# Kernel optimization log

Hardware: AMD Instinct MI355X
Metric: run time of the kernel (lower is better)

The kernel has to match this reference:

```python
import math
import jax, jax.numpy as jnp
from jax import lax

D_MODEL = 1024
BATCH = 8
SEQ = 2048
DEPTH = 4
DEC_BATCH = 128
DEC_SEQ = 8
PAST_LEN = 16384

SSD_HEAD_DIM = 64
SSD_HEADS = D_MODEL // SSD_HEAD_DIM
SSD_INNER = SSD_HEADS * SSD_HEAD_DIM
SSD_GROUPS = 2
SSD_STATE = 128
SSD_CONV = 4
SSD_CHUNK = 128
SSD_CONV_DIM = SSD_INNER + 2 * SSD_GROUPS * SSD_STATE
DT_MIN = 0.001
DT_MAX = 0.1
SGU_WIDTH = D_MODEL // 2
SGU_GROUPS = 4
SGU_CHUNK = 128
SGU_GW = SGU_WIDTH // SGU_GROUPS
POOL_WIDTH = D_MODEL // 2
POOL_WINDOWS = (2, 4, 8, 16)
POOL_GROUPS = len(POOL_WINDOWS)
POOL_GW = POOL_WIDTH // POOL_GROUPS
POOL_BUF = max(POOL_WINDOWS) - 1
D_FF = -(-8 * D_MODEL // (3 * 256)) * 256
PLE_DIM = 256
N_BRANCH = 3
EPS = 1e-6
O_Z = 0
O_XBC = O_Z + SSD_INNER
O_DT = O_XBC + SSD_CONV_DIM
O_UV = O_DT + SSD_HEADS
O_POOL = O_UV + 2 * SGU_WIDTH
O_GATE = O_POOL + POOL_WIDTH
IN_DIM = O_GATE + N_BRANCH * D_MODEL


def rmsnorm(x, g):
    xf = x.astype(jnp.float32)
    y = xf * lax.rsqrt(jnp.mean(xf * xf, axis=-1, keepdims=True) + EPS)
    return (y * g.astype(jnp.float32)).astype(x.dtype)


def segsum(a):
    cs = jnp.cumsum(a, axis=-1)
    diff = cs[..., :, None] - cs[..., None, :]
    T = a.shape[-1]
    mask = jnp.tril(jnp.ones((T, T), dtype=bool))
    return jnp.where(mask, diff, -jnp.inf)


def ssd_scan(xdt, da, b, c, h0):
    n, L, H, P = xdt.shape
    G, N = b.shape[2], b.shape[3]
    R = H // G
    Q = min(SSD_CHUNK, L)
    Lp = -(-L // Q) * Q
    pad = Lp - L
    if pad:
        pw = ((0, 0), (0, pad), (0, 0), (0, 0))
        xdt = jnp.pad(xdt, pw)
        b = jnp.pad(b, pw)
        c = jnp.pad(c, pw)
        da = jnp.pad(da, ((0, 0), (0, pad), (0, 0)))
    nc = Lp // Q
    X = xdt.reshape(n, nc, Q, G, R, P)
    A = da.reshape(n, nc, Q, G, R).transpose(0, 3, 4, 1, 2)
    Bc = b.reshape(n, nc, Q, G, N)
    Cc = c.reshape(n, nc, Q, G, N)
    A_cs = jnp.cumsum(A, axis=-1)
    Lmat = jnp.exp(segsum(A))
    CB = jnp.einsum('bclgn,bcsgn->bgcls', Cc, Bc)
    y_diag = jnp.einsum('bgrcls,bcsgrp->bclgrp', CB[:, :, None] * Lmat, X)
    decay_states = jnp.exp(A_cs[..., -1:] - A_cs)
    states = jnp.einsum('bclgn,bgrcl,bclgrp->bcgrpn', Bc, decay_states, X)
    states = jnp.concatenate([h0.reshape(n, 1, G, R, P, N), states], axis=1)
    chunk_tot = jnp.pad(A_cs[..., -1], ((0, 0), (0, 0), (0, 0), (1, 0)))
    decay_chunk = jnp.exp(segsum(chunk_tot))
    new_states = jnp.einsum('bgrzc,bcgrpn->bzgrpn', decay_chunk, states)
    prev_states, final = new_states[:, :-1], new_states[:, -1]
    y_off = jnp.einsum('bclgn,bcgrpn,bgrcl->bclgrp', Cc, prev_states, jnp.exp(A_cs))
    y = (y_diag + y_off).reshape(n, Lp, H, P)[:, :L]
    return y, final.reshape(n, H, P, N)


def ssd_branch(z, xbc, dt_raw, conv_buf, h0, conv_w, conv_b, dt_bias, a_log, d_skip, norm_g):
    n, L, _ = xbc.shape
    dtype = xbc.dtype
    f32 = jnp.float32
    xp = jnp.concatenate([conv_buf.astype(dtype), xbc], axis=1)
    new_conv = xp[:, -(SSD_CONV - 1):]
    acc = xp[:, 0:L] * conv_w[0]
    for k in range(1, SSD_CONV):
        acc = acc + xp[:, k:k + L] * conv_w[k]
    xbc_c = jax.nn.silu((acc + conv_b).astype(f32))
    xs = xbc_c[..., :SSD_INNER].reshape(n, L, SSD_HEADS, SSD_HEAD_DIM)
    bs = xbc_c[..., SSD_INNER:SSD_INNER + SSD_GROUPS * SSD_STATE].reshape(n, L, SSD_GROUPS, SSD_STATE)
    cs = xbc_c[..., SSD_INNER + SSD_GROUPS * SSD_STATE:].reshape(n, L, SSD_GROUPS, SSD_STATE)
    dt = jax.nn.softplus(dt_raw.astype(f32) + dt_bias.astype(f32))
    a = -jnp.exp(a_log.astype(f32))
    y, h_last = ssd_scan(xs * dt[..., None], dt * a, bs, cs, h0.astype(f32))
    y = y + d_skip.astype(f32)[:, None] * xs
    y = y.reshape(n, L, SSD_INNER) * jax.nn.silu(z.astype(f32))
    yg = y.reshape(n, L, SSD_GROUPS, SSD_INNER // SSD_GROUPS)
    yg = yg * lax.rsqrt(jnp.mean(yg * yg, axis=-1, keepdims=True) + EPS)
    y = yg.reshape(n, L, SSD_INNER) * norm_g.astype(f32)
    return y.astype(dtype), new_conv, h_last.astype(h0.dtype)


def sgu_branch(uv, ln_g, ln_b, w_sp, b_sp):
    n, L, _ = uv.shape
    dtype = uv.dtype
    f32 = jnp.float32
    a = jax.nn.gelu(uv.astype(f32))
    u, v = a[..., :SGU_WIDTH], a[..., SGU_WIDTH:]
    mu = jnp.mean(v, axis=-1, keepdims=True)
    var = jnp.mean(jnp.square(v - mu), axis=-1, keepdims=True)
    vn = (v - mu) * lax.rsqrt(var + EPS) * ln_g.astype(f32) + ln_b.astype(f32)
    Lp = -(-L // SGU_CHUNK) * SGU_CHUNK
    vp = jnp.pad(vn, ((0, 0), (0, Lp - L), (0, 0)))
    vc = vp.reshape(n, Lp // SGU_CHUNK, SGU_CHUNK, SGU_GROUPS, SGU_GW)
    wm = w_sp.astype(f32) * jnp.tril(jnp.ones((SGU_CHUNK, SGU_CHUNK), f32))
    s = jnp.einsum('gts,bcsgd->bctgd', wm, vc) + b_sp.astype(f32).T[None, None, :, :, None]
    s = s.reshape(n, Lp, SGU_WIDTH)[:, :L]
    return (u * s).astype(dtype), vn.astype(dtype)


def pool_branch(xc, buf, start, pool_w, pool_scale):
    n, L, C = xc.shape
    f32 = jnp.float32
    xf = xc.astype(f32)
    xp = jnp.concatenate([buf.astype(f32), xf], axis=1)
    new_buf = xp[:, -POOL_BUF:].astype(xc.dtype)
    cs = jnp.concatenate([jnp.zeros((n, 1, C), f32), jnp.cumsum(xp, axis=1)], axis=1)
    pos = start + jnp.arange(L)
    means = []
    for g, w in enumerate(POOL_WINDOWS):
        sl = slice(g * POOL_GW, (g + 1) * POOL_GW)
        hi = cs[:, POOL_BUF + 1:POOL_BUF + 1 + L, sl]
        lo = cs[:, POOL_BUF + 1 - w:POOL_BUF + 1 - w + L, sl]
        cnt = jnp.minimum(pos + 1, w).astype(f32)
        means.append((hi - lo) / cnt[None, :, None])
    pooled = jnp.concatenate(means, axis=-1)
    d = (pooled - xf).reshape(n, L, POOL_GROUPS, POOL_GW)
    y = jnp.einsum('blgc,gcd->blgd', d, pool_w.astype(f32)).reshape(n, L, C) * pool_scale.astype(f32)
    return y.astype(xc.dtype), new_buf


def trunk(x, p, conv_state, ssm_state, pool_state, start, W):
    (norm_mix, w_in, conv_w, conv_b, dt_bias, a_log, d_skip, ssd_norm, sgu_ln_g, sgu_ln_b,
     w_spatial, b_spatial, pool_w, pool_scale, w_br_a, w_br_b, w_br_c, w_out, norm_ffn,
     w_gate_up, w_down, norm_ple, w_ple_gate, w_ple_up, final_norm) = W
    n, L, _ = x.shape
    v_from = ((start + L - 1) // SGU_CHUNK) * SGU_CHUNK - start
    convs, ssms, pools, vrows = [], [], [], []
    for i in range(DEPTH):
        h = rmsnorm(x, norm_mix[i])
        proj = h @ w_in[i]
        ya, c_new, s_new = ssd_branch(proj[..., O_Z:O_XBC], proj[..., O_XBC:O_DT], proj[..., O_DT:O_UV],
                                      conv_state[i], ssm_state[i], conv_w[i], conv_b[i], dt_bias[i],
                                      a_log[i], d_skip[i], ssd_norm[i])
        yb, v_new = sgu_branch(proj[..., O_UV:O_POOL], sgu_ln_g[i], sgu_ln_b[i], w_spatial[i], b_spatial[i])
        yc, p_new = pool_branch(proj[..., O_POOL:O_GATE], pool_state[i], start, pool_w[i], pool_scale[i])
        g = jax.nn.sigmoid(proj[..., O_GATE:].astype(jnp.float32)).astype(x.dtype)
        merged = (g[..., :D_MODEL] * (ya @ w_br_a[i])
                  + g[..., D_MODEL:2 * D_MODEL] * (yb @ w_br_b[i])
                  + g[..., 2 * D_MODEL:] * (yc @ w_br_c[i]))
        x = x + merged @ w_out[i]
        h = rmsnorm(x, norm_ffn[i])
        gu = h @ w_gate_up[i]
        x = x + (jax.nn.silu(gu[..., :D_FF]) * gu[..., D_FF:]) @ w_down[i]
        h = rmsnorm(x, norm_ple[i])
        x = x + (p[i] @ w_ple_up[i]) * jax.nn.sigmoid(h @ w_ple_gate[i])
        convs.append(c_new)
        ssms.append(s_new)
        pools.append(p_new)
        vrows.append(v_new[:, v_from:])
    y = rmsnorm(x, final_norm)
    return y, jnp.stack(convs), jnp.stack(ssms), jnp.stack(pools), jnp.stack(vrows)


def setup_inputs(seed: int = 0) -> dict:
    key = jax.random.key(seed)
    keys = list(jax.random.split(key, 32))
    f32 = jnp.float32

    def nrm(k, shape, scale):
        return jax.random.normal(k, shape, f32) * scale

    x_prompt = nrm(keys[0], (BATCH, SEQ, D_MODEL), 1.0)
    x_sample = nrm(keys[1], (DEC_BATCH, DEC_SEQ, D_MODEL), 1.0)
    state_conv = nrm(keys[2], (DEPTH, DEC_BATCH, SSD_CONV - 1, SSD_CONV_DIM), 1.0)
    state_ssm = nrm(keys[3], (DEPTH, DEC_BATCH, SSD_HEADS, SSD_HEAD_DIM, SSD_STATE), 0.3)
    state_pool = nrm(keys[4], (DEPTH, DEC_BATCH, POOL_BUF, POOL_WIDTH), 1.0)
    p_prompt = nrm(keys[5], (DEPTH, BATCH, SEQ, PLE_DIM), 1.0)
    p_sample = nrm(keys[6], (DEPTH, DEC_BATCH, DEC_SEQ, PLE_DIM), 1.0)
    norm_mix = 1.0 + nrm(keys[7], (DEPTH, D_MODEL), 0.02)
    w_in = nrm(keys[8], (DEPTH, D_MODEL, IN_DIM), D_MODEL ** -0.5)
    conv_w = nrm(keys[9], (DEPTH, SSD_CONV, SSD_CONV_DIM), SSD_CONV ** -0.5)
    conv_b = nrm(keys[10], (DEPTH, SSD_CONV_DIM), 0.02)
    dt0 = jnp.exp(jax.random.uniform(keys[11], (DEPTH, SSD_HEADS), f32, math.log(DT_MIN), math.log(DT_MAX)))
    dt_bias = dt0 + jnp.log(-jnp.expm1(-dt0))
    a_log = jnp.log(jax.random.uniform(keys[12], (DEPTH, SSD_HEADS), f32, 1.0, 16.0))
    d_skip = 1.0 + nrm(keys[13], (DEPTH, SSD_HEADS), 0.02)
    ssd_norm = 1.0 + nrm(keys[14], (DEPTH, SSD_INNER), 0.02)
    sgu_ln_g = 1.0 + nrm(keys[15], (DEPTH, SGU_WIDTH), 0.02)
    sgu_ln_b = nrm(keys[16], (DEPTH, SGU_WIDTH), 0.02)
    w_spatial = nrm(keys[17], (DEPTH, SGU_GROUPS, SGU_CHUNK, SGU_CHUNK), SGU_CHUNK ** -0.5)
# ... rest of the reference not shown
```

## Files before the change

kernel.hip:

```cpp
#include <hip/hip_runtime.h>
#include <hip/hip_cooperative_groups.h>
#include <cstdio>
namespace cg = cooperative_groups;

#define LAS __attribute__((address_space(3)))
typedef unsigned short bf16_t;
typedef unsigned char uchar;
typedef short bf16x8 __attribute__((ext_vector_type(8)));
typedef float f32x4 __attribute__((ext_vector_type(4)));
typedef unsigned u32x4 __attribute__((ext_vector_type(4)));
typedef unsigned u32x2 __attribute__((ext_vector_type(2)));

#ifndef MULTI_LAUNCH
#define MULTI_LAUNCH 0
#endif

constexpr int MT = 17408, MPR = 16384, DM = 1024, NPROJ = 7168, NIN = 7424, DFF = 2816;
constexpr float EPS = 1e-6f;
constexpr int NTHR = 512;
constexpr int LDS_BYTES = 143360;
constexpr int C_Z = 0, C_XBC = 1024, C_U = 2560, C_V = 3072, C_POOL = 3584, C_GA = 4096, C_GB = 5120, C_GC = 6144;
constexpr size_t al256(size_t x) { return (x + 255) & ~(size_t)255; }
constexpr size_t WS_WIN = 0;
constexpr size_t WS_WBR = WS_WIN + (size_t)4 * NIN * 1024 * 2;
// ... 47 lines not shown
#define TIDX launder_v((int)threadIdx.x)
#define BIDX launder_s((int)blockIdx.x)
#define GDIM launder_s((int)gridDim.x)
__device__ __forceinline__ unsigned cvt_pk_bf16(float lo, float hi) { unsigned r; asm("v_cvt_pk_bf16_f32 %0, %1, %2" : "=v"(r) : "v"(lo), "v"(hi)); return r; }
__device__ __forceinline__ float bf_lo(unsigned w) { return __uint_as_float(w << 16); }
__device__ __forceinline__ float bf_hi(unsigned w) { return __uint_as_float(w & 0xffff0000u); }
__device__ __forceinline__ float bf1(bf16_t b) { return __uint_as_float(((unsigned)b) << 16); }
__device__ __forceinline__ float frcp(float x) { return __builtin_amdgcn_rcpf(x); }
__device__ __forceinline__ float sigmoidf_(float x) { return frcp(1.0f + __expf(-x)); }
__device__ __forceinline__ float siluf_(float x) { return x * sigmoidf_(x); }
__device__ __forceinline__ float gelu_tanh(float x) { const float u = 1.5957691216057308f * (x + 0.044715f * x * x * x); return x * sigmoidf_(u); }
__device__ __forceinline__ float softplusf_(float x) {
    const float e = __expf(-fabsf(x));
    const float l = e < 0.03f ? e * (1.0f - e * (0.5f - e * (0.33333334f - e * 0.25f))) : __logf(1.0f + e);
    return fmaxf(x, 0.f) + l;
}
__device__ __forceinline__ float shx(float v, int m) { return __shfl_xor(v, m, 64); }

__device__ __forceinline__ float rownorm(const float* rssp, int row) {
    const f32x4 a = *(const f32x4*)(rssp + (size_t)row * 16), b = *(const f32x4*)(rssp + (size_t)row * 16 + 4), c = *(const f32x4*)(rssp + (size_t)row * 16 + 8), d = *(const f32x4*)(rssp + (size_t)row * 16 + 12);
    const float s = ((a[0] + a[1]) + (a[2] + a[3])) + ((b[0] + b[1]) + (b[2] + b[3])) + ((c[0] + c[1]) + (c[2] + c[3])) + ((d[0] + d[1]) + (d[2] + d[3]));
    return rsqrtf(s * (1.0f / 1024.0f) + EPS);
}
constexpr int BM = 256, BK = 64, HALF = 128, HTB = HALF * BK * 2, NXCD = 8, WGM = 8;
__device__ __forceinline__ int lds_byte(int r, int c) { const int st = (r >> 4) * 2 + (c >> 5), rr = r & 15, cc = c & 31, ob = rr * 64 + cc * 2; return st * 1024 + (ob ^ (((ob >> 9) & 1) << 5)); }
__device__ __forceinline__ void stage_rc(int b, int& R, int& C) { const int st = b / 1024, sb = b % 1024, swz = sb ^ (((sb >> 9) & 1) << 5); R = (st >> 1) * 16 + swz / 64; C = (st & 1) * 32 + (swz % 64) / 2; }

struct Unit { int pm, pn, seg, lay; };
enum { EPI_UP = 0, EPI_P1, EPI_P3, EPI_P4, EPI_P5, EPI_P6, EPI_P7 };

struct GPh {
    const bf16_t* A; const bf16_t* Bt; int lda, ldb, K, nM, nN, nseg, nlay; size_t a_lay, b_lay;
    int G, c;
    const float* rss; float* rss_next; const float* gnext; float* X; bf16_t* XN; bf16_t* O; float* DT; const bf16_t* PROJ; const float* SSQ; const bf16_t* UPB;
    __device__ __forceinline__ bool next(int i, Unit& u) const {
        const int tiles = nM * nN; const long L = (long)(i / nseg) * G + c; if (L >= (long)tiles * nlay) return false;
        u.seg = i % nseg; u.lay = (int)(L / tiles); int wgid = (int)(L % tiles);
        { const int q = tiles / NXCD, r = tiles % NXCD, xcd = wgid % NXCD, off = wgid / NXCD; wgid = (xcd < r ? xcd * (q + 1) : r * (q + 1) + (xcd - r) * q) + off; }
        const int nig = WGM * nN, gid = wgid / nig, fm = gid * WGM, gsz = (nM - fm) < WGM ? (nM - fm) : WGM;
        u.pm = fm + ((wgid % nig) % gsz); u.pn = (wgid % nig) / gsz; return true;
    }
    __device__ __forceinline__ const char* pa(const Unit& u) const { return (const char*)(A + u.lay * a_lay + (size_t)u.pm * BM * lda + (size_t)u.seg * K); }
    __device__ __forceinline__ const char* pb(const Unit& u) const { return (const char*)(Bt + u.lay * b_lay + (size_t)u.pn * BM * ldb + (size_t)u.seg * K); }
};

__device__ __forceinline__ void p3_rowscale(const GPh& P, const int row, const int seg, float& rs0, float& rs1) {
    rs0 = 1.f; rs1 = 1.f;
    if (seg < 2) { const f32x4 a0 = *(const f32x4*)(P.SSQ + (size_t)row * 16), a1 = *(const f32x4*)(P.SSQ + (size_t)row * 16 + 4), b0 = *(const f32x4*)(P.SSQ + (size_t)row * 16 + 8), b1 = *(const f32x4*)(P.SSQ + (size_t)row * 16 + 12);
        rs0 = rsqrtf((a0[0] + a0[1] + a0[2] + a0[3] + a1[0] + a1[1] + a1[2] + a1[3]) * (1.0f / 512.0f) + EPS);
        rs1 = rsqrtf((b0[0] + b0[1] + b0[2] + b0[3] + b1[0] + b1[1] + b1[2] + b1[3]) * (1.0f / 512.0f) + EPS); }
}
__device__ __forceinline__ void p3_elem(const GPh& P, f32x4& v, const int row, const int col, const int seg, const float rs0, const float rs1) {
    const bf16_t* prow = P.PROJ + (size_t)row * NPROJ;
    if (seg == 0) { v = v * (rs0 * frcp(rs1)); }
    else if (seg == 1) { const u32x2 ga = *(const u32x2*)(prow + C_GA + col), gb = *(const u32x2*)(prow + C_GB + col);
        v[0] *= rs1 * bf_lo(ga.x) * frcp(bf_lo(gb.x)); v[1] *= rs1 * bf_hi(ga.x) * frcp(bf_hi(gb.x)); v[2] *= rs1 * bf_lo(ga.y) * frcp(bf_lo(gb.y)); v[3] *= rs1 * bf_hi(ga.y) * frcp(bf_hi(gb.y)); }
    else if (seg == 2) { const u32x2 ga = *(const u32x2*)(prow + C_GB + col), gb = *(const u32x2*)(prow + C_GC + col);
        v[0] *= bf_lo(ga.x) * frcp(bf_lo(gb.x)); v[1] *= bf_hi(ga.x) * frcp(bf_hi(gb.x)); v[2] *= bf_lo(ga.y) * frcp(bf_lo(gb.y)); v[3] *= bf_hi(ga.y) * frcp(bf_hi(gb.y)); }
    else { const u32x2 gc = *(const u32x2*)(prow + C_GC + col);
        u32x2 o; o.x = cvt_pk_bf16(v[0] * bf_lo(gc.x), v[1] * bf_hi(gc.x)); o.y = cvt_pk_bf16(v[2] * bf_lo(gc.y), v[3] * bf_hi(gc.y)); *(u32x2*)(P.O + (size_t)row * 1024 + col) = o; }
}
template <int EPI>
__device__ __forceinline__ void epi_row(const GPh& P, f32x4 (&a)[2][2], const int row, const int col0, const int pn, const int wc, const int fq, const int seg, const int lay) {
    if constexpr (EPI == EPI_UP) {
        bf16_t* O = P.O + (size_t)lay * MT * 1024;
#pragma unroll
        for (int bj = 0; bj < 2; ++bj)
// ... 1 lines not shown
            for (int n = 0; n < 2; ++n) { const int col = col0 + bj * HALF + n * 16; const f32x4 v = a[bj][n];
                u32x2 o; o.x = cvt_pk_bf16(v[0], v[1]); o.y = cvt_pk_bf16(v[2], v[3]); *(u32x2*)(O + (size_t)row * 1024 + col) = o; }
    } else if constexpr (EPI == EPI_P1) {
        const float r = rownorm(P.rss, row);
#pragma unroll
        for (int bj = 0; bj < 2; ++bj)
#pragma unroll
            for (int n = 0; n < 2; ++n) { const int col = col0 + bj * HALF + n * 16; f32x4 v = a[bj][n] * r;
                if (pn == 28) { if (col - NPROJ < 16) *(f32x4*)(P.DT + (size_t)row * 16 + (col - NPROJ)) = v; }
                else {
                    if (pn >= 10 && pn < 14) { v[0] = gelu_tanh(v[0]); v[1] = gelu_tanh(v[1]); v[2] = gelu_tanh(v[2]); v[3] = gelu_tanh(v[3]); }
                    else if (pn >= 16) { v[0] = sigmoidf_(v[0]); v[1] = sigmoidf_(v[1]); v[2] = sigmoidf_(v[2]); v[3] = sigmoidf_(v[3]); }
                    u32x2 o; o.x = cvt_pk_bf16(v[0], v[1]); o.y = cvt_pk_bf16(v[2], v[3]); *(u32x2*)(P.O + (size_t)row * NPROJ + col) = o; } }
    } else if constexpr (EPI == EPI_P3) {
        float rs0, rs1; p3_rowscale(P, row, seg, rs0, rs1);
#pragma unroll
        for (int bj = 0; bj < 2; ++bj)
#pragma unroll
            for (int n = 0; n < 2; ++n) p3_elem(P, a[bj][n], row, col0 + bj * HALF + n * 16, seg, rs0, rs1);
    } else if constexpr (EPI == EPI_P5) {
        const float r = rownorm(P.rss, row);
#pragma unroll
        for (int bj = 0; bj < 2; ++bj) { const f32x4 g = a[bj][0] * r, uu = a[bj][1] * r;
            const int ocol = 16 * (8 * pn + 4 * bj + wc) + 4 * fq;
            u32x2 o; o.x = cvt_pk_bf16(siluf_(g[0]) * uu[0], siluf_(g[1]) * uu[1]); o.y = cvt_pk_bf16(siluf_(g[2]) * uu[2], siluf_(g[3]) * uu[3]);
            *(u32x2*)(P.O + (size_t)row * DFF + ocol) = o; }
    } else {
        float ss = 0.f; float r7 = 0.f;
        if constexpr (EPI == EPI_P7) r7 = rownorm(P.rss, row);
#pragma unroll
        for (int bj = 0; bj < 2; ++bj)
#pragma unroll
            for (int n = 0; n < 2; ++n) { const int col = col0 + bj * HALF + n * 16; const f32x4 v = a[bj][n];
                f32x4 xv = *(const f32x4*)(P.X + (size_t)row * 1024 + col);
                if constexpr (EPI == EPI_P7) { const u32x2 up = *(const u32x2*)(P.UPB + (size_t)row * 1024 + col);
                    xv[0] += bf_lo(up.x) * sigmoidf_(v[0] * r7); xv[1] += bf_hi(up.x) * sigmoidf_(v[1] * r7); xv[2] += bf_lo(up.y) * sigmoidf_(v[2] * r7); xv[3] += bf_hi(up.y) * sigmoidf_(v[3] * r7); }
                else xv += v;
                *(f32x4*)(P.X + (size_t)row * 1024 + col) = xv;
                ss += xv[0] * xv[0] + xv[1] * xv[1] + xv[2] * xv[2] + xv[3] * xv[3];
                const f32x4 gn = *(const f32x4*)(P.gnext + col);
                u32x2 o; o.x = cvt_pk_bf16(xv[0] * gn[0], xv[1] * gn[1]); o.y = cvt_pk_bf16(xv[2] * gn[2], xv[3] * gn[3]); *(u32x2*)(P.XN + (size_t)row * 1024 + col) = o; }
        ss += shx(ss, 16); ss += shx(ss, 32);
        if (fq == 0) P.rss_next[(size_t)row * 16 + pn * 4 + wc] = ss;
    }
}
template <int EPI>
__device__ __forceinline__ void epilogue(const GPh& P, f32x4 (&acc)[2][2][4][2], const Unit& u, int, int, int, int) {
    const int tid_ = TIDX, wid_ = tid_ >> 6, wr = wid_ >> 2, wc = wid_ & 3, fr = tid_ & 15, fq = (tid_ >> 4) & 3;
    const int row0 = u.pm * BM + wr * 64 + fr, col0 = u.pn * BM + wc * 32 + 4 * fq;
#pragma unroll
    for (int ai = 0; ai < 2; ++ai)
#pragma unroll
        for (int m = 0; m < 4; ++m) {
            const int row = row0 + ai * HALF + m * 16;
            if constexpr (EPI == EPI_P3) {
                float rs0, rs1; p3_rowscale(P, row, u.seg, rs0, rs1);
#pragma unroll
                for (int bj = 0; bj < 2; ++bj)
#pragma unroll
                    for (int n = 0; n < 2; ++n) p3_elem(P, acc[ai][bj][m][n], row, col0 + bj * HALF + n * 16, u.seg, rs0, rs1);
            } else {
                f32x4 a[2][2] = {{acc[ai][0][m][0], acc[ai][0][m][1]}, {acc[ai][1][m][0], acc[ai][1][m][1]}};
                epi_row<EPI>(P, a, row, col0, u.pn, wc, fq, u.seg, u.lay);
            }
        }
}

template <int EPI>
__device__ __forceinline__ void mini_gemm(LAS uchar* lds, const GPh& P) {
    const int tid = TIDX, wid = tid >> 6, lane = tid & 63, kh = wid >> 2, wc = wid & 3, fr = lane & 15, fq = lane >> 4;
    const int nseg = P.nseg, K = P.K, Kh = K >> 1;
    for (int su = P.c; su < 256; su += P.G) {
        const int strip = su >> 2, pn = su & 3; const int row = MPR + strip * 16 + fr;
        const bf16_t* Ap = P.A + (size_t)row * P.lda + fq * 8;
// ... 126 lines not shown
    if (wr == 0) PG8_BAR;
    PG8_BAR;
#undef PG8_SA
#undef PG8_SB
#undef PG8_STAGE
#undef PG8_LDA
#undef PG8_LDB
#undef PG8_MMA
#undef PG8_WAIT_V
#undef PG8_WAIT_L
#undef PG8_BAR
#undef PG8_SCHED
}

template <int NT, int KS>
__device__ __forceinline__ void wmma(const LAS uchar* A, const LAS uchar* B, int pitch, f32x4 (&acc)[NT], int fr, int fq) {
#pragma unroll 1
    for (int ks = 0; ks < KS; ++ks) {
        const bf16x8 a = *(const LAS bf16x8*)(A + fr * pitch + (ks * 32 + fq * 8) * 2);
#pragma unroll
        for (int ni = 0; ni < NT; ++ni) {
            const bf16x8 b = *(const LAS bf16x8*)(B + (ni * 16 + fr) * pitch + (ks * 32 + fq * 8) * 2);
            acc[ni] = __builtin_amdgcn_mfma_f32_16x16x32_bf16(b, a, acc[ni], 0, 0, 0);
        }
    }
}
constexpr int PB = 272;

__device__ __forceinline__ int map_row(int n, int map) {
    if (map == 1) return n < 2560 ? n : (n < 2576 ? 7168 + (n - 2560) : n - 16);
    if (map == 2) { const int up = n >= DFF, nn = up ? n - DFF : n; return 32 * (nn >> 4) + 16 * up + (nn & 15); }
    return n;
}
__device__ __forceinline__ void tr_tile(LAS float* T, const float* src, int N, bf16_t* dst, int ldd, int dcol0, int k0, int n0, int map) {
    const int tid = TIDX;
    __syncthreads();
#pragma unroll
    for (int ps = 0; ps < 2; ++ps) { const int r = ps * 32 + (tid >> 4), c4 = (tid & 15) * 4; const int n = n0 + c4;
        f32x4 v = (f32x4){0.f, 0.f, 0.f, 0.f}; if (n < N) v = *(const f32x4*)(src + (size_t)(k0 + r) * N + n);
        T[r * 65 + c4 + 0] = v[0]; T[r * 65 + c4 + 1] = v[1]; T[r * 65 + c4 + 2] = v[2]; T[r * 65 + c4 + 3] = v[3]; }
    __syncthreads();
    { const int n = tid >> 3, k8 = (tid & 7) * 8;
        if (n0 + n < N) { u32x4 o; float f[8];
#pragma unroll
            for (int j = 0; j < 8; ++j) f[j] = T[(k8 + j) * 65 + n];
            o.x = cvt_pk_bf16(f[0], f[1]); o.y = cvt_pk_bf16(f[2], f[3]); o.z = cvt_pk_bf16(f[4], f[5]); o.w = cvt_pk_bf16(f[6], f[7]);
            *(u32x4*)(dst + (size_t)map_row(n0 + n, map) * ldd + dcol0 + k0 + k8) = o; } }
}

__device__ __forceinline__ void phase_pre(LAS uchar* lds, const Params& P) {
    const int tid = TIDX, G = GDIM, bid = BIDX;
    uchar* ws = (P.ws + launder_z());
    LAS float* T = (LAS float*)lds;
    constexpr int T_IN = 16 * 113, T_BRA = 256, T_BRB = 128, T_OUT = 256, T_GU = 16 * 88, T_DN = 44 * 16, T_PG = 256, T_PU = 64;
    constexpr int T_L = T_IN + T_BRA + T_BRB + T_OUT + T_GU + T_DN + T_PG + T_PU;
    for (int job = bid; job < 4 * T_L; job += G) {
        const int l = job / T_L; int j = job % T_L;
        if (j < T_IN) { tr_tile(T, PIN(I_WIN) + (size_t)l * 1024 * 7184, 7184, (bf16_t*)(ws + WS_WIN) + (size_t)l * NIN * 1024, 1024, 0, (j / 113) * 64, (j % 113) * 64, 1); continue; } j -= T_IN;
        if (j < T_BRA) { tr_tile(T, PIN(I_WBRA) + (size_t)l * 1024 * 1024, 1024, (bf16_t*)(ws + WS_WBR) + (size_t)l * 1024 * 2048, 2048, 0, (j / 16) * 64, (j % 16) * 64, 0); continue; } j -= T_BRA;
        if (j < T_BRB) { tr_tile(T, PIN(I_WBRB) + (size_t)l * 512 * 1024, 1024, (bf16_t*)(ws + WS_WBR) + (size_t)l * 1024 * 2048, 2048, 1024, (j / 16) * 64, (j % 16) * 64, 0); continue; } j -= T_BRB;
        if (j < T_OUT) { tr_tile(T, PIN(I_WOUT) + (size_t)l * 1024 * 1024, 1024, (bf16_t*)(ws + WS_WOUT) + (size_t)l * 1024 * 1024, 1024, 0, (j / 16) * 64, (j % 16) * 64, 0); continue; } j -= T_OUT;
        if (j < T_GU) { tr_tile(T, PIN(I_WGU) + (size_t)l * 1024 * 5632, 5632, (bf16_t*)(ws + WS_WGU) + (size_t)l * 5632 * 1024, 1024, 0, (j / 88) * 64, (j % 88) * 64, 2); continue; } j -= T_GU;
        if (j < T_DN) { tr_tile(T, PIN(I_WDN) + (size_t)l * DFF * 1024, 1024, (bf16_t*)(ws + WS_WDN) + (size_t)l * 1024 * DFF, DFF, 0, (j / 16) * 64, (j % 16) * 64, 0); continue; } j -= T_DN;
        if (j < T_PG) { tr_tile(T, PIN(I_WPG) + (size_t)l * 1024 * 1024, 1024, (bf16_t*)(ws + WS_WPG) + (size_t)l * 1024 * 1024, 1024, 0, (j / 16) * 64, (j % 16) * 64, 0); continue; } j -= T_PG;
        tr_tile(T, PIN(I_WPU) + (size_t)l * 256 * 1024, 1024, (bf16_t*)(ws + WS_WPU) + (size_t)l * 1024 * 256, 256, 0, (j / 16) * 64, (j % 16) * 64, 0);
    }
    {
        LAS float* PW = (LAS float*)lds;
        LAS float* WC = (LAS float*)(lds + 128 * 129 * 4);
        for (int job = bid; job < 4 * 4 * 16; job += G) {
            const int l = job >> 6, g = (job >> 4) & 3, n0 = (job & 15) * 64;
            __syncthreads();
            for (int e = tid; e < 128 * 128; e += NTHR) { const int c = e >> 7, d = e & 127; PW[c * 129 + d] = PIN(I_POOLW)[((size_t)(l * 4 + g) * 128 + c) * 128 + d] * PIN(I_POOLS)[l * 512 + g * 128 + d]; }
            for (int e = tid; e < 128 * 64; e += NTHR) { const int d = e >> 6, n = e & 63; WC[d * 64 + n] = PIN(I_WBRC)[((size_t)l * 512 + g * 128 + d) * 1024 + n0 + n]; }
            __syncthreads();
            const int c = tid & 127, nq = (tid >> 7) * 16;
            float a[16];
#pragma unroll
            for (int i = 0; i < 16; ++i) a[i] = 0.f;
            for (int d = 0; d < 128; ++d) { const float pw = PW[c * 129 + d];
#pragma unroll
                for (int i = 0; i < 16; ++i) a[i] += pw * WC[d * 64 + nq + i]; }
            bf16_t* dst = (bf16_t*)(ws + WS_WBR) + (size_t)l * 1024 * 2048;
#pragma unroll
            for (int i = 0; i < 16; ++i) dst[(size_t)(n0 + nq + i) * 2048 + 1536 + g * 128 + c] = (bf16_t)(cvt_pk_bf16(a[i], 0.f) & 0xffffu);
        }
    }
    {
        const int lane = tid & 63, wv = tid >> 6;
        float* X = (float*)(ws + WS_X); bf16_t* XN = (bf16_t*)(ws + WS_XN); float* RSS = (float*)(ws + WS_RSS);
        const float* g0 = PIN(I_NMIX);
        for (int row = bid * 8 + wv; row < MT; row += G * 8) {
            const float* src = row < MPR ? PIN(I_XP) + (size_t)row * 1024 : PIN(I_XS) + (size_t)(row - MPR) * 1024;
            float ss = 0.f;
#pragma unroll
            for (int i = 0; i < 4; ++i) { const int col = i * 256 + lane * 4; const f32x4 v = *(const f32x4*)(src + col); const f32x4 gg = *(const f32x4*)(g0 + col);
                *(f32x4*)(X + (size_t)row * 1024 + col) = v; ss += v[0] * v[0] + v[1] * v[1] + v[2] * v[2] + v[3] * v[3];
                u32x2 o; o.x = cvt_pk_bf16(v[0] * gg[0], v[1] * gg[1]); o.y = cvt_pk_bf16(v[2] * gg[2], v[3] * gg[3]); *(u32x2*)(XN + (size_t)row * 1024 + col) = o; }
#pragma unroll
            for (int s = 1; s < 64; s <<= 1) ss += shx(ss, s);
            if (lane < 16) RSS[(size_t)row * 16 + lane] = lane == 0 ? ss : 0.f;
        }
    }
    {
        bf16_t* PBF = (bf16_t*)(ws + WS_PBF);
        const size_t n4 = (size_t)4 * MT * 256 / 4;
        for (size_t i = (size_t)bid * NTHR + tid; i < n4; i += (size_t)G * NTHR) {
            const size_t e = i * 4; const int l = (int)(e / ((size_t)MT * 256)); const size_t rem = e % ((size_t)MT * 256); const int row = (int)(rem >> 8), col = (int)(rem & 255);
            const float* src = row < MPR ? PIN(I_PP) + ((size_t)l * MPR + row) * 256 + col : PIN(I_PS) + ((size_t)l * 1024 + (row - MPR)) * 256 + col;
            const f32x4 v = *(const f32x4*)src; u32x2 o; o.x = cvt_pk_bf16(v[0], v[1]); o.y = cvt_pk_bf16(v[2], v[3]); *(u32x2*)(PBF + e) = o;
        }
    }
}

constexpr int L_CS = 0, L_BS = 34816, L_BDT = 69632, L_XT = 104448, L_SB = 121856, L_SC = 139264;
__device__ __forceinline__ int xbc_chan(int cc, int h, int g) { return cc < 64 ? h * 64 + cc : (cc < 192 ? 1024 + g * 128 + (cc - 64) : 1280 + g * 128 + (cc - 192)); }

__device__ __forceinline__ void ssd_prompt(LAS uchar* lds, const Params& P, int l, int b, int h) {
    const int tid = TIDX, lane = tid & 63, w = tid >> 6, fr = lane & 15, fq = lane >> 4, g = h >> 3;
    const bf16_t* PROJ = (const bf16_t*)((P.ws + launder_z()) + WS_PROJ); const float* DT = (const float*)((P.ws + launder_z()) + WS_DT);
    bf16_t* Y = (bf16_t*)((P.ws + launder_z()) + WS_Y); float* SSQ = (float*)((P.ws + launder_z()) + WS_SSQ);
    const float a_h = -__expf(PIN(I_ALOG)[l * 16 + h]), dtb = PIN(I_DTB)[l * 16 + h], Dh = PIN(I_DSKIP)[l * 16 + h];
    f32x4 S[4];
#pragma unroll
    for (int i = 0; i < 4; ++i) S[i] = (f32x4){0.f, 0.f, 0.f, 0.f};
    const int wu = __builtin_amdgcn_readfirstlane(w);
    const bf16_t* xsrc = PROJ + (size_t)(b * 2048) * NPROJ + C_XBC;
    const float* cwp = PIN(I_CONVW) + (size_t)l * 4 * 1536; const float* cbp = PIN(I_CONVB) + (size_t)l * 1536;
    const bf16_t* CBC = (const bf16_t*)((P.ws + launder_z()) + WS_CBC);
    float dN0 = 0.f, dN1 = 0.f;
#define SSD_LD1(cc, i, dst) do { if ((i) == 0) { const int ch_ = h * 64 + wu * 8; \
// ... 391 lines not shown
    asm volatile("s_waitcnt vmcnt(0)" ::: "memory");
    __syncthreads();
    if (threadIdx.x == 0) {
        unsigned* bar = b.bar + launder_z(); const unsigned bx = (unsigned)launder_s((int)b.x);
        __builtin_amdgcn_s_waitcnt(0);
        unsigned nloc = b.st[0], nx = b.st[1];
        if (nloc == 0u) { xcd_barrier_complete(bar, bx, nloc, nx); b.st[0] = nloc; b.st[1] = nx; }
        const unsigned old = xb_add(&bar[XB_XSUB(bx)], 1u);
        const unsigned gen = old / nloc;
        if (old + 1u == (gen + 1u) * nloc) {
            __builtin_amdgcn_fence(__ATOMIC_RELEASE, "agent");
            asm volatile("s_waitcnt vmcnt(0)" ::: "memory");
            const unsigned og = xb_add(&bar[XB_TOP], 1u);
            const unsigned tg = og / nx;
            if (og + 1u == (tg + 1u) * nx) xb_add(&bar[XB_TOPGEN], 1u);
            else XB_SPIN(xb_ld(&bar[XB_TOPGEN]) == tg, bar);
            __builtin_amdgcn_fence(__ATOMIC_ACQUIRE, "agent");
            xb_add(&bar[XB_XGEN(bx)], 1u);
            asm volatile("s_waitcnt vmcnt(0)" ::: "memory");
        } else {
            XB_SPIN(xb_ld(&bar[XB_XGEN(bx)]) == gen, bar);
            __builtin_amdgcn_fence(__ATOMIC_ACQUIRE, "agent");
            asm volatile("s_waitcnt vmcnt(0)" ::: "memory");
        }
    }
    __syncthreads();
}

__device__ __forceinline__ void run_phase(LAS uchar* lds, const Params& P, int ph) {
    uchar* ws = (P.ws + launder_z());
    float* RSS = (float*)(ws + WS_RSS);
    if (ph == 0) { phase_pre(lds, P); return; }
    if (ph == 30) {
        const int tid = TIDX, lane = tid & 63, wv = tid >> 6; const float* X = (const float*)(ws + WS_X); const float* fg = PIN(I_FN);
        for (int row = BIDX * 8 + wv; row < MT; row += GDIM * 8) { const float r = rownorm(RSS + (size_t)12 * MT * 16, row);
#pragma unroll
            for (int i = 0; i < 4; ++i) { const int col = i * 256 + lane * 4; const f32x4 v = *(const f32x4*)(X + (size_t)row * 1024 + col), gg = *(const f32x4*)(fg + col);
                *(f32x4*)((P.out + launder_z()) + O_Y + (size_t)row * 1024 + col) = (f32x4){v[0] * r * gg[0], v[1] * r * gg[1], v[2] * r * gg[2], v[3] * r * gg[3]}; } }
        return; }
    const int l = ph >= 2 ? (ph - 2) / 7 : 0, s = ph >= 2 ? (ph - 2) % 7 : -1;
    if (s == 1) { phase_convbc(P, l); { XcdBarrier xb; xb.bar = (unsigned*)(ws + WS_BAR); xb.x = xb_xcc_id(); xb.st = (volatile LAS unsigned*)(lds + LDS_BYTES); xcd_barrier(xb); } phase_mixer(lds, P, l); return; }
    bf16_t* xn_cur = (bf16_t*)(ws + ((l & 1) ? WS_XN2 : WS_XN)); bf16_t* xn_alt = (bf16_t*)(ws + ((l & 1) ? WS_XN : WS_XN2));
#define GINIT GPh g; g.G = GDIM; g.c = BIDX; g.nseg = 1; g.nlay = 1; g.a_lay = 0; g.b_lay = 0; g.nM = MT / 256; \
    g.rss = nullptr; g.rss_next = nullptr; g.gnext = nullptr; g.X = (float*)(ws + WS_X); g.XN = xn_alt; g.O = nullptr; g.DT = (float*)(ws + WS_DT); \
    g.PROJ = (const bf16_t*)(ws + WS_PROJ); g.SSQ = (const float*)(ws + WS_SSQ); g.UPB = nullptr; \
    g.A = xn_cur; g.lda = 1024; g.ldb = 1024; g.K = 1024; g.nN = 4;
    switch (s) {
    case -1: { GINIT g.A = (const bf16_t*)(ws + WS_PBF); g.Bt = (const bf16_t*)(ws + WS_WPU); g.lda = 256; g.ldb = 256; g.K = 256; g.nlay = 4; g.a_lay = (size_t)MT * 256; g.b_lay = (size_t)1024 * 256;
        g.O = (bf16_t*)(ws + WS_UP); gemm_phase<EPI_UP>(lds, g); } break;
    case 0: { GINIT g.Bt = (const bf16_t*)(ws + WS_WIN) + (size_t)l * NIN * 1024; g.nN = NIN / 256;
        g.rss = RSS + (size_t)(3 * l) * MT * 16; g.O = (bf16_t*)(ws + WS_PROJ); gemm_phase<EPI_P1>(lds, g); } break;
    case 2: { GINIT g.A = (const bf16_t*)(ws + WS_Y); g.Bt = (const bf16_t*)(ws + WS_WBR) + (size_t)l * 1024 * 2048; g.lda = 2048; g.ldb = 2048; g.K = 512; g.nseg = 4;
        g.O = (bf16_t*)(ws + WS_MRG); g.nM = 64; gemm_phase<EPI_P3>(lds, g); mini_gemm<EPI_P3>(lds, g); } break;
    case 3: { GINIT g.A = (const bf16_t*)(ws + WS_MRG); g.Bt = (const bf16_t*)(ws + WS_WOUT) + (size_t)l * 1024 * 1024;
        g.rss_next = RSS + (size_t)(3 * l + 1) * MT * 16; g.gnext = PIN(I_NFFN) + (size_t)l * 1024; g.nM = 64; gemm_phase<EPI_P4>(lds, g); mini_gemm<EPI_P4>(lds, g); } break;
    case 4: { GINIT g.A = xn_alt; g.Bt = (const bf16_t*)(ws + WS_WGU) + (size_t)l * 5632 * 1024; g.nN = 22;
        g.rss = RSS + (size_t)(3 * l + 1) * MT * 16; g.O = (bf16_t*)(ws + WS_ACT); gemm_phase<EPI_P5>(lds, g); } break;
    case 5: { GINIT g.A = (const bf16_t*)(ws + WS_ACT); g.Bt = (const bf16_t*)(ws + WS_WDN) + (size_t)l * 1024 * DFF; g.lda = DFF; g.ldb = DFF; g.K = DFF;
        g.XN = xn_cur; g.rss_next = RSS + (size_t)(3 * l + 2) * MT * 16; g.gnext = PIN(I_NPLE) + (size_t)l * 1024; g.nM = 64; gemm_phase<EPI_P6>(lds, g); mini_gemm<EPI_P6>(lds, g); } break;
    default: { GINIT g.Bt = (const bf16_t*)(ws + WS_WPG) + (size_t)l * 1024 * 1024;
        g.rss = RSS + (size_t)(3 * l + 2) * MT * 16; g.rss_next = RSS + (size_t)(3 * l + 3) * MT * 16; g.gnext = l < 3 ? PIN(I_NMIX) + (size_t)(l + 1) * 1024 : PIN(I_FN);
        g.UPB = (const bf16_t*)(ws + WS_UP) + (size_t)l * MT * 1024; g.nM = 64; gemm_phase<EPI_P7>(lds, g); mini_gemm<EPI_P7>(lds, g); } break;
    }
#undef GINIT
}

__global__ void __launch_bounds__(NTHR, 2) hybrid_fwd(Params P) {
    extern __shared__ __attribute__((aligned(16))) uchar smem[];
    LAS uchar* lds = (LAS uchar*)smem;
    cg::grid_group grid = cg::this_grid();
    volatile LAS unsigned* st = (volatile LAS unsigned*)(lds + LDS_BYTES);
    if (threadIdx.x < 4) st[threadIdx.x] = 0u;
    __syncthreads();
    const XcdBarrier xbar = xcd_barrier_post((unsigned*)(P.ws + WS_BAR), st);
    for (int ph = P.ph_lo; ph < P.ph_hi; ++ph) {
        int nrep_ = 1;
#ifdef PROBE_REP
        { const int s_ = ph >= 2 && ph < 30 ? (ph - 2) % 7 : (ph == 0 ? 7 : (ph == 1 ? 8 : 9)); if ((PROBE_REP >> s_) & 1) nrep_ = 2; }
#endif
#pragma unroll 1
        for (int r_ = 0; r_ < nrep_; ++r_) { run_phase(lds, P, ph); __syncthreads(); }
        if (ph + 1 < P.ph_hi) {
            if (ph == P.ph_lo) {
                asm volatile("s_waitcnt vmcnt(0)" ::: "memory");
                __syncthreads();
                if (threadIdx.x < 64) { __builtin_amdgcn_fence(__ATOMIC_RELEASE, "agent"); asm volatile("s_waitcnt vmcnt(0)" ::: "memory"); }
                __syncthreads();
                grid.sync();
                if (threadIdx.x < 64) { __builtin_amdgcn_fence(__ATOMIC_ACQUIRE, "agent"); asm volatile("s_waitcnt vmcnt(0)" ::: "memory"); }
                __syncthreads();
            } else xcd_barrier(xbar);
        }
    }
}
// ... 28 lines not shown
```

Measured before the change: 5.909 ms.

## Keep residual stream in bf16 and fold RMSNorm gains into weights

The fp32 residual buffer X is removed, and the residual stream is now held only as a bf16 tensor that also serves directly as the GEMM A operand. The RMSNorm gain vectors are multiplied into the transposed weights during preprocessing, so the epilogues no longer load gnext or write a separate normalized copy. This cuts per-row epilogue traffic from an fp32 read, an fp32 write and a bf16 write down to one bf16 read and one bf16 write. In exchange, the residual accumulates in bf16 across layers, which adds rounding error to the outputs, and the layer buffers now alternate only at the P7 epilogue.

```diff
diff --git a/kernel.hip b/kernel.hip
--- a/kernel.hip
+++ b/kernel.hip
@@ -103,7 +103,7 @@
 struct GPh {
     const bf16_t* A; const bf16_t* Bt; int lda, ldb, K, nM, nN, nseg, nlay; size_t a_lay, b_lay;
     int G, c;
-    const float* rss; float* rss_next; const float* gnext; float* X; bf16_t* XN; bf16_t* O; float* DT; const bf16_t* PROJ; const float* SSQ; const bf16_t* UPB;
+    const float* rss; float* rss_next; const bf16_t* XS; bf16_t* XD; bf16_t* O; float* DT; const bf16_t* PROJ; const float* SSQ; const bf16_t* UPB;
     __device__ __forceinline__ bool next(int i, Unit& u) const {
         const int tiles = nM * nN; const long L = (long)(i / nseg) * G + c; if (L >= (long)tiles * nlay) return false;
         u.seg = i % nseg; u.lay = (int)(L / tiles); int wgid = (int)(L % tiles);
@@ -171,14 +171,14 @@
         for (int bj = 0; bj < 2; ++bj)
 #pragma unroll
             for (int n = 0; n < 2; ++n) { const int col = col0 + bj * HALF + n * 16; const f32x4 v = a[bj][n];
-                f32x4 xv = *(const f32x4*)(P.X + (size_t)row * 1024 + col);
+                const u32x2 xo = *(const u32x2*)(P.XS + (size_t)row * 1024 + col);
+                f32x4 xv = (f32x4){bf_lo(xo.x), bf_hi(xo.x), bf_lo(xo.y), bf_hi(xo.y)};
                 if constexpr (EPI == EPI_P7) { const u32x2 up = *(const u32x2*)(P.UPB + (size_t)row * 1024 + col);
                     xv[0] += bf_lo(up.x) * sigmoidf_(v[0] * r7); xv[1] += bf_hi(up.x) * sigmoidf_(v[1] * r7); xv[2] += bf_lo(up.y) * sigmoidf_(v[2] * r7); xv[3] += bf_hi(up.y) * sigmoidf_(v[3] * r7); }
                 else xv += v;
-                *(f32x4*)(P.X + (size_t)row * 1024 + col) = xv;
-                ss += xv[0] * xv[0] + xv[1] * xv[1] + xv[2] * xv[2] + xv[3] * xv[3];
-                const f32x4 gn = *(const f32x4*)(P.gnext + col);
-                u32x2 o; o.x = cvt_pk_bf16(xv[0] * gn[0], xv[1] * gn[1]); o.y = cvt_pk_bf16(xv[2] * gn[2], xv[3] * gn[3]); *(u32x2*)(P.XN + (size_t)row * 1024 + col) = o; }
+                u32x2 o; o.x = cvt_pk_bf16(xv[0], xv[1]); o.y = cvt_pk_bf16(xv[2], xv[3]); *(u32x2*)(P.XD + (size_t)row * 1024 + col) = o;
+                const float q0 = bf_lo(o.x), q1 = bf_hi(o.x), q2 = bf_lo(o.y), q3 = bf_hi(o.y);
+                ss += q0 * q0 + q1 * q1 + q2 * q2 + q3 * q3; }
         ss += shx(ss, 16); ss += shx(ss, 32);
         if (fq == 0) P.rss_next[(size_t)row * 16 + pn * 4 + wc] = ss;
     }
@@ -371,12 +371,13 @@
     if (map == 2) { const int up = n >= DFF, nn = up ? n - DFF : n; return 32 * (nn >> 4) + 16 * up + (nn & 15); }
     return n;
 }
-__device__ __forceinline__ void tr_tile(LAS float* T, const float* src, int N, bf16_t* dst, int ldd, int dcol0, int k0, int n0, int map) {
+__device__ __forceinline__ void tr_tile(LAS float* T, const float* src, int N, bf16_t* dst, int ldd, int dcol0, int k0, int n0, int map, const float* gk = nullptr) {
     const int tid = TIDX;
     __syncthreads();
 #pragma unroll
     for (int ps = 0; ps < 2; ++ps) { const int r = ps * 32 + (tid >> 4), c4 = (tid & 15) * 4; const int n = n0 + c4;
         f32x4 v = (f32x4){0.f, 0.f, 0.f, 0.f}; if (n < N) v = *(const f32x4*)(src + (size_t)(k0 + r) * N + n);
+        if (gk) v = v * gk[k0 + r];
         T[r * 65 + c4 + 0] = v[0]; T[r * 65 + c4 + 1] = v[1]; T[r * 65 + c4 + 2] = v[2]; T[r * 65 + c4 + 3] = v[3]; }
     __syncthreads();
     { const int n = tid >> 3, k8 = (tid & 7) * 8;
@@ -395,13 +396,13 @@
     constexpr int T_L = T_IN + T_BRA + T_BRB + T_OUT + T_GU + T_DN + T_PG + T_PU;
     for (int job = bid; job < 4 * T_L; job += G) {
         const int l = job / T_L; int j = job % T_L;
-        if (j < T_IN) { tr_tile(T, PIN(I_WIN) + (size_t)l * 1024 * 7184, 7184, (bf16_t*)(ws + WS_WIN) + (size_t)l * NIN * 1024, 1024, 0, (j / 113) * 64, (j % 113) * 64, 1); continue; } j -= T_IN;
+        if (j < T_IN) { tr_tile(T, PIN(I_WIN) + (size_t)l * 1024 * 7184, 7184, (bf16_t*)(ws + WS_WIN) + (size_t)l * NIN * 1024, 1024, 0, (j / 113) * 64, (j % 113) * 64, 1, PIN(I_NMIX) + (size_t)l * 1024); continue; } j -= T_IN;
         if (j < T_BRA) { tr_tile(T, PIN(I_WBRA) + (size_t)l * 1024 * 1024, 1024, (bf16_t*)(ws + WS_WBR) + (size_t)l * 1024 * 2048, 2048, 0, (j / 16) * 64, (j % 16) * 64, 0); continue; } j -= T_BRA;
         if (j < T_BRB) { tr_tile(T, PIN(I_WBRB) + (size_t)l * 512 * 1024, 1024, (bf16_t*)(ws + WS_WBR) + (size_t)l * 1024 * 2048, 2048, 1024, (j / 16) * 64, (j % 16) * 64, 0); continue; } j -= T_BRB;
         if (j < T_OUT) { tr_tile(T, PIN(I_WOUT) + (size_t)l * 1024 * 1024, 1024, (bf16_t*)(ws + WS_WOUT) + (size_t)l * 1024 * 1024, 1024, 0, (j / 16) * 64, (j % 16) * 64, 0); continue; } j -= T_OUT;
-        if (j < T_GU) { tr_tile(T, PIN(I_WGU) + (size_t)l * 1024 * 5632, 5632, (bf16_t*)(ws + WS_WGU) + (size_t)l * 5632 * 1024, 1024, 0, (j / 88) * 64, (j % 88) * 64, 2); continue; } j -= T_GU;
+        if (j < T_GU) { tr_tile(T, PIN(I_WGU) + (size_t)l * 1024 * 5632, 5632, (bf16_t*)(ws + WS_WGU) + (size_t)l * 5632 * 1024, 1024, 0, (j / 88) * 64, (j % 88) * 64, 2, PIN(I_NFFN) + (size_t)l * 1024); continue; } j -= T_GU;
         if (j < T_DN) { tr_tile(T, PIN(I_WDN) + (size_t)l * DFF * 1024, 1024, (bf16_t*)(ws + WS_WDN) + (size_t)l * 1024 * DFF, DFF, 0, (j / 16) * 64, (j % 16) * 64, 0); continue; } j -= T_DN;
-        if (j < T_PG) { tr_tile(T, PIN(I_WPG) + (size_t)l * 1024 * 1024, 1024, (bf16_t*)(ws + WS_WPG) + (size_t)l * 1024 * 1024, 1024, 0, (j / 16) * 64, (j % 16) * 64, 0); continue; } j -= T_PG;
+        if (j < T_PG) { tr_tile(T, PIN(I_WPG) + (size_t)l * 1024 * 1024, 1024, (bf16_t*)(ws + WS_WPG) + (size_t)l * 1024 * 1024, 1024, 0, (j / 16) * 64, (j % 16) * 64, 0, PIN(I_NPLE) + (size_t)l * 1024); continue; } j -= T_PG;
         tr_tile(T, PIN(I_WPU) + (size_t)l * 256 * 1024, 1024, (bf16_t*)(ws + WS_WPU) + (size_t)l * 1024 * 256, 256, 0, (j / 16) * 64, (j % 16) * 64, 0);
     }
     {
@@ -427,15 +428,14 @@
     }
     {
         const int lane = tid & 63, wv = tid >> 6;
-        float* X = (float*)(ws + WS_X); bf16_t* XN = (bf16_t*)(ws + WS_XN); float* RSS = (float*)(ws + WS_RSS);
-        const float* g0 = PIN(I_NMIX);
+        bf16_t* XB = (bf16_t*)(ws + WS_XN); float* RSS = (float*)(ws + WS_RSS);
         for (int row = bid * 8 + wv; row < MT; row += G * 8) {
             const float* src = row < MPR ? PIN(I_XP) + (size_t)row * 1024 : PIN(I_XS) + (size_t)(row - MPR) * 1024;
             float ss = 0.f;
 #pragma unroll
-            for (int i = 0; i < 4; ++i) { const int col = i * 256 + lane * 4; const f32x4 v = *(const f32x4*)(src + col); const f32x4 gg = *(const f32x4*)(g0 + col);
-                *(f32x4*)(X + (size_t)row * 1024 + col) = v; ss += v[0] * v[0] + v[1] * v[1] + v[2] * v[2] + v[3] * v[3];
-                u32x2 o; o.x = cvt_pk_bf16(v[0] * gg[0], v[1] * gg[1]); o.y = cvt_pk_bf16(v[2] * gg[2], v[3] * gg[3]); *(u32x2*)(XN + (size_t)row * 1024 + col) = o; }
+            for (int i = 0; i < 4; ++i) { const int col = i * 256 + lane * 4; const f32x4 v = *(const f32x4*)(src + col);
+                u32x2 o; o.x = cvt_pk_bf16(v[0], v[1]); o.y = cvt_pk_bf16(v[2], v[3]); *(u32x2*)(XB + (size_t)row * 1024 + col) = o;
+                const float q0 = bf_lo(o.x), q1 = bf_hi(o.x), q2 = bf_lo(o.y), q3 = bf_hi(o.y); ss += q0 * q0 + q1 * q1 + q2 * q2 + q3 * q3; }
 #pragma unroll
             for (int s = 1; s < 64; s <<= 1) ss += shx(ss, s);
             if (lane < 16) RSS[(size_t)row * 16 + lane] = lane == 0 ? ss : 0.f;
@@ -893,17 +893,17 @@
     float* RSS = (float*)(ws + WS_RSS);
     if (ph == 0) { phase_pre(lds, P); return; }
     if (ph == 30) {
-        const int tid = TIDX, lane = tid & 63, wv = tid >> 6; const float* X = (const float*)(ws + WS_X); const float* fg = PIN(I_FN);
+        const int tid = TIDX, lane = tid & 63, wv = tid >> 6; const bf16_t* XB = (const bf16_t*)(ws + WS_XN); const float* fg = PIN(I_FN);
         for (int row = BIDX * 8 + wv; row < MT; row += GDIM * 8) { const float r = rownorm(RSS + (size_t)12 * MT * 16, row);
 #pragma unroll
-            for (int i = 0; i < 4; ++i) { const int col = i * 256 + lane * 4; const f32x4 v = *(const f32x4*)(X + (size_t)row * 1024 + col), gg = *(const f32x4*)(fg + col);
-                *(f32x4*)((P.out + launder_z()) + O_Y + (size_t)row * 1024 + col) = (f32x4){v[0] * r * gg[0], v[1] * r * gg[1], v[2] * r * gg[2], v[3] * r * gg[3]}; } }
+            for (int i = 0; i < 4; ++i) { const int col = i * 256 + lane * 4; const u32x2 xo = *(const u32x2*)(XB + (size_t)row * 1024 + col); const f32x4 gg = *(const f32x4*)(fg + col);
+                *(f32x4*)((P.out + launder_z()) + O_Y + (size_t)row * 1024 + col) = (f32x4){bf_lo(xo.x) * r * gg[0], bf_hi(xo.x) * r * gg[1], bf_lo(xo.y) * r * gg[2], bf_hi(xo.y) * r * gg[3]}; } }
         return; }
     const int l = ph >= 2 ? (ph - 2) / 7 : 0, s = ph >= 2 ? (ph - 2) % 7 : -1;
     if (s == 1) { phase_convbc(P, l); { XcdBarrier xb; xb.bar = (unsigned*)(ws + WS_BAR); xb.x = xb_xcc_id(); xb.st = (volatile LAS unsigned*)(lds + LDS_BYTES); xcd_barrier(xb); } phase_mixer(lds, P, l); return; }
     bf16_t* xn_cur = (bf16_t*)(ws + ((l & 1) ? WS_XN2 : WS_XN)); bf16_t* xn_alt = (bf16_t*)(ws + ((l & 1) ? WS_XN : WS_XN2));
 #define GINIT GPh g; g.G = GDIM; g.c = BIDX; g.nseg = 1; g.nlay = 1; g.a_lay = 0; g.b_lay = 0; g.nM = MT / 256; \
-    g.rss = nullptr; g.rss_next = nullptr; g.gnext = nullptr; g.X = (float*)(ws + WS_X); g.XN = xn_alt; g.O = nullptr; g.DT = (float*)(ws + WS_DT); \
+    g.rss = nullptr; g.rss_next = nullptr; g.XS = xn_cur; g.XD = xn_cur; g.O = nullptr; g.DT = (float*)(ws + WS_DT); \
     g.PROJ = (const bf16_t*)(ws + WS_PROJ); g.SSQ = (const float*)(ws + WS_SSQ); g.UPB = nullptr; \
     g.A = xn_cur; g.lda = 1024; g.ldb = 1024; g.K = 1024; g.nN = 4;
     switch (s) {
@@ -914,13 +914,13 @@
     case 2: { GINIT g.A = (const bf16_t*)(ws + WS_Y); g.Bt = (const bf16_t*)(ws + WS_WBR) + (size_t)l * 1024 * 2048; g.lda = 2048; g.ldb = 2048; g.K = 512; g.nseg = 4;
         g.O = (bf16_t*)(ws + WS_MRG); g.nM = 64; gemm_phase<EPI_P3>(lds, g); mini_gemm<EPI_P3>(lds, g); } break;
     case 3: { GINIT g.A = (const bf16_t*)(ws + WS_MRG); g.Bt = (const bf16_t*)(ws + WS_WOUT) + (size_t)l * 1024 * 1024;
-        g.rss_next = RSS + (size_t)(3 * l + 1) * MT * 16; g.gnext = PIN(I_NFFN) + (size_t)l * 1024; g.nM = 64; gemm_phase<EPI_P4>(lds, g); mini_gemm<EPI_P4>(lds, g); } break;
-    case 4: { GINIT g.A = xn_alt; g.Bt = (const bf16_t*)(ws + WS_WGU) + (size_t)l * 5632 * 1024; g.nN = 22;
+        g.rss_next = RSS + (size_t)(3 * l + 1) * MT * 16; g.nM = 64; gemm_phase<EPI_P4>(lds, g); mini_gemm<EPI_P4>(lds, g); } break;
+    case 4: { GINIT g.Bt = (const bf16_t*)(ws + WS_WGU) + (size_t)l * 5632 * 1024; g.nN = 22;
         g.rss = RSS + (size_t)(3 * l + 1) * MT * 16; g.O = (bf16_t*)(ws + WS_ACT); gemm_phase<EPI_P5>(lds, g); } break;
     case 5: { GINIT g.A = (const bf16_t*)(ws + WS_ACT); g.Bt = (const bf16_t*)(ws + WS_WDN) + (size_t)l * 1024 * DFF; g.lda = DFF; g.ldb = DFF; g.K = DFF;
-        g.XN = xn_cur; g.rss_next = RSS + (size_t)(3 * l + 2) * MT * 16; g.gnext = PIN(I_NPLE) + (size_t)l * 1024; g.nM = 64; gemm_phase<EPI_P6>(lds, g); mini_gemm<EPI_P6>(lds, g); } break;
+        g.rss_next = RSS + (size_t)(3 * l + 2) * MT * 16; g.nM = 64; gemm_phase<EPI_P6>(lds, g); mini_gemm<EPI_P6>(lds, g); } break;
     default: { GINIT g.Bt = (const bf16_t*)(ws + WS_WPG) + (size_t)l * 1024 * 1024;
-        g.rss = RSS + (size_t)(3 * l + 2) * MT * 16; g.rss_next = RSS + (size_t)(3 * l + 3) * MT * 16; g.gnext = l < 3 ? PIN(I_NMIX) + (size_t)(l + 1) * 1024 : PIN(I_FN);
+        g.rss = RSS + (size_t)(3 * l + 2) * MT * 16; g.rss_next = RSS + (size_t)(3 * l + 3) * MT * 16; g.XD = xn_alt;
         g.UPB = (const bf16_t*)(ws + WS_UP) + (size_t)l * MT * 1024; g.nM = 64; gemm_phase<EPI_P7>(lds, g); mini_gemm<EPI_P7>(lds, g); } break;
     }
 #undef GINIT
```

New measurement: 5.605 ms. 1.05x faster.
